# Performance work log

Measured on AMD Instinct MI355X. Metric: run time of the kernel, lower is better.

The kernel has to match this reference:

```python
"""Hybrid decoder trunk: 2 layers of a parallel-branch (Griffin-style gated merge) block with
stick-breaking attention and forgetting (FoX) attention, followed by a PEER product-key
single-neuron expert FFN and a Gemma-3n-style gated per-layer input embedding.

Inputs:
  x  (BATCH, SEQ, D_MODEL) float32 residual stream
  p  (DEPTH, BATCH, SEQ, PLE_DIM) float32 per-layer input embeddings
  plus per-layer parameters stacked along a leading DEPTH axis.
Output: (BATCH, SEQ, D_MODEL) after the final RMSNorm.
"""
import jax, jax.numpy as jnp
from jax import lax
import numpy as np

D_MODEL = 2048
BATCH = 4
SEQ = 4096
DEPTH = 2

HEAD_DIM = 128
N_HEADS_SB = 8
N_HEADS_FOX = 8
WIDTH_SB = N_HEADS_SB * HEAD_DIM
WIDTH_FOX = N_HEADS_FOX * HEAD_DIM
Q_BLOCK = 128
PEER_HEADS = 8
PEER_KEYS = 128
PEER_TOPK = 16
PEER_HALF = 128
PEER_QDIM = 2 * PEER_HALF
N_EXPERTS = PEER_KEYS * PEER_KEYS
TOKEN_CHUNK = 128
PLE_DIM = 256
EPS = 1e-6

IN_SIZES = [WIDTH_SB, WIDTH_SB, WIDTH_SB,
            WIDTH_FOX, WIDTH_FOX, WIDTH_FOX,
            N_HEADS_FOX,
            D_MODEL, D_MODEL]
IN_COLS = sum(IN_SIZES)
IN_SPLITS = [int(c) for c in np.cumsum(IN_SIZES)[:-1]]


def _rmsnorm(t, g):
    t32 = t.astype(jnp.float32)
    y = t32 * lax.rsqrt(jnp.mean(t32 * t32, axis=-1, keepdims=True) + EPS)
    return (y * g.astype(jnp.float32)).astype(t.dtype)


def _heads(t, n_heads):
    b, s, _ = t.shape
    return t.reshape(b, s, n_heads, HEAD_DIM).transpose(0, 2, 1, 3)


def _blocks(t):
    b, h, s = t.shape[:3]
    t = t.reshape(b, h, s // Q_BLOCK, Q_BLOCK, *t.shape[3:])
    return jnp.moveaxis(t, 2, 0)


def _unblocks(o):
    nb, b, h, q, hd = o.shape
    return o.transpose(1, 0, 3, 2, 4).reshape(b, nb * q, h * hd)


def stick_breaking_attention(q, k, v):
    """A[t,s] = beta_ts * prod_{s<j<t}(1-beta_tj), beta = sigmoid(q.k/sqrt(d)), s < t."""
    s_len = q.shape[2]
    scale = HEAD_DIM ** -0.5
    k32 = k.astype(jnp.float32)
    v32 = v.astype(jnp.float32)
    spos = jnp.arange(s_len)

    def block(args):
        qb, start = args
        z = jnp.einsum('bhqd,bhkd->bhqk', qb.astype(jnp.float32), k32) * scale
        tpos = start + jnp.arange(Q_BLOCK)
        strict = spos[None, :] < tpos[:, None]
        log_1m = jnp.where(strict, jax.nn.log_sigmoid(-z), 0.0)
        after = lax.cumsum(log_1m, axis=3, reverse=True) - log_1m
        a = jnp.where(strict, jnp.exp(jax.nn.log_sigmoid(z) + after), 0.0)
        return jnp.einsum('bhqk,bhkd->bhqd', a, v32)

    starts = jnp.arange(s_len // Q_BLOCK, dtype=jnp.int32) * Q_BLOCK
    o = lax.map(block, (_blocks(q), starts))
    return _unblocks(o).astype(v.dtype)


def forgetting_attention(q, k, v, log_f):
    """Softmax attention with logit[t,s] += F[t] - F[s], F = cumsum(log f), s <= t."""
    s_len = q.shape[2]
    scale = HEAD_DIM ** -0.5
    k32 = k.astype(jnp.float32)
    v32 = v.astype(jnp.float32)
    f_cum = jnp.cumsum(log_f, axis=2)
    spos = jnp.arange(s_len)

    def block(args):
        qb, fq, start = args
        z = (jnp.einsum('bhqd,bhkd->bhqk', qb.astype(jnp.float32), k32) * scale
             + fq[..., :, None] - f_cum[:, :, None, :])
        tpos = start + jnp.arange(Q_BLOCK)
        causal = spos[None, :] <= tpos[:, None]
        w = jax.nn.softmax(jnp.where(causal, z, -jnp.inf), axis=-1)
        return jnp.einsum('bhqk,bhkd->bhqd', w, v32)

    starts = jnp.arange(s_len // Q_BLOCK, dtype=jnp.int32) * Q_BLOCK
    o = lax.map(block, (_blocks(q), _blocks(f_cum), starts))
    return _unblocks(o).astype(v.dtype)


def peer_ffn(xn, w_query, sub_keys, expert_u, expert_v):
    """PEER: product-key retrieval of single-neuron experts, 8 heads x top-16."""
    b, s, d = xn.shape
    q = (xn @ w_query).astype(jnp.float32).reshape(b, s, PEER_HEADS, 2, PEER_HALF)
    scores = jnp.einsum('bshpc,hpkc->bshpk', q, sub_keys.astype(jnp.float32))
    s1, i1 = lax.top_k(scores[..., 0, :], PEER_TOPK)
    s2, i2 = lax.top_k(scores[..., 1, :], PEER_TOPK)
    cand_s = (s1[..., :, None] + s2[..., None, :]).reshape(b, s, PEER_HEADS, PEER_TOPK * PEER_TOPK)
    cand_i = (i1[..., :, None] * PEER_KEYS + i2[..., None, :]).reshape(b, s, PEER_HEADS, PEER_TOPK * PEER_TOPK)
    top_s, pos = lax.top_k(cand_s, PEER_TOPK)
    idx = jnp.take_along_axis(cand_i, pos, axis=-1)
    gate = jax.nn.softmax(top_s, axis=-1).astype(xn.dtype)

    n_chunks = (b * s) // TOKEN_CHUNK
    xc = xn.reshape(n_chunks, TOKEN_CHUNK, d)
    ic = idx.reshape(n_chunks, TOKEN_CHUNK, PEER_HEADS, PEER_TOPK)
    gc = gate.reshape(n_chunks, TOKEN_CHUNK, PEER_HEADS, PEER_TOPK)

    def chunk(args):
        xb, ib, gb = args
        hidden = jax.nn.gelu(jnp.einsum('chkd,cd->chk', expert_u[ib], xb), approximate=False)
        return jnp.einsum('chk,chkd->cd', gb * hidden, expert_v[ib])

    out = lax.map(chunk, (xc, ic, gc))
    return out.reshape(b, s, d)


def setup_inputs(seed: int = 0) -> dict:
    key = jax.random.key(seed)
    ks = jax.random.split(key, 20)

    def nrm(k, shape, scale):
        return jax.random.normal(k, shape, jnp.float32) * scale

    return {
        "x": nrm(ks[0], (BATCH, SEQ, D_MODEL), 1.0),
        "p": nrm(ks[1], (DEPTH, BATCH, SEQ, PLE_DIM), 1.0),
        "norm_mix_g": 1.0 + nrm(ks[2], (DEPTH, D_MODEL), 0.02),
        "w_in": nrm(ks[3], (DEPTH, D_MODEL, IN_COLS), D_MODEL ** -0.5),
        "b_forget": jnp.linspace(1.0, 5.0, N_HEADS_FOX, dtype=jnp.float32)[None, :]
                    + nrm(ks[4], (DEPTH, N_HEADS_FOX), 0.1),
        "w_branch_sb": nrm(ks[5], (DEPTH, WIDTH_SB, D_MODEL), WIDTH_SB ** -0.5),
        "w_branch_fox": nrm(ks[6], (DEPTH, WIDTH_FOX, D_MODEL), WIDTH_FOX ** -0.5),
        "w_out": nrm(ks[7], (DEPTH, D_MODEL, D_MODEL), D_MODEL ** -0.5),
        "norm_ffn_g": 1.0 + nrm(ks[8], (DEPTH, D_MODEL), 0.02),
        "w_query": nrm(ks[9], (DEPTH, D_MODEL, PEER_HEADS * PEER_QDIM), D_MODEL ** -0.5),
        "sub_keys": nrm(ks[10], (DEPTH, PEER_HEADS, 2, PEER_KEYS, PEER_HALF), PEER_HALF ** -0.5),
        "expert_u": nrm(ks[11], (DEPTH, N_EXPERTS, D_MODEL), D_MODEL ** -0.5),
        "expert_v": nrm(ks[12], (DEPTH, N_EXPERTS, D_MODEL), (PEER_HEADS * PEER_TOPK) ** -0.5),
        "norm_ple_g": 1.0 + nrm(ks[13], (DEPTH, D_MODEL), 0.02),
        "w_ple": nrm(ks[14], (DEPTH, PLE_DIM, D_MODEL), PLE_DIM ** -0.5),
        "w_ple_gate": nrm(ks[15], (DEPTH, D_MODEL, D_MODEL), D_MODEL ** -0.5),
        "final_norm_g": 1.0 + nrm(ks[16], (D_MODEL,), 0.02),
    }


def reference(x, p, norm_mix_g, w_in, b_forget, w_branch_sb, w_branch_fox, w_out,
              norm_ffn_g, w_query, sub_keys, expert_u, expert_v,
              norm_ple_g, w_ple, w_ple_gate, final_norm_g):
    h = x
    for i in range(DEPTH):
        xn = _rmsnorm(h, norm_mix_g[i])
        proj = xn @ w_in[i]
        q_sb, k_sb, v_sb, q_fx, k_fx, v_fx, f_logit, g_sb, g_fx = jnp.split(proj, IN_SPLITS, axis=-1)

        o_sb = stick_breaking_attention(_heads(q_sb, N_HEADS_SB), _heads(k_sb, N_HEADS_SB),
                                        _heads(v_sb, N_HEADS_SB))
        log_f = jax.nn.log_sigmoid(f_logit.astype(jnp.float32)
                                   + b_forget[i].astype(jnp.float32)).transpose(0, 2, 1)
        o_fx = forgetting_attention(_heads(q_fx, N_HEADS_FOX), _heads(k_fx, N_HEADS_FOX),
                                    _heads(v_fx, N_HEADS_FOX), log_f)

        merged = (jax.nn.sigmoid(g_sb) * (o_sb @ w_branch_sb[i])
                  + jax.nn.sigmoid(g_fx) * (o_fx @ w_branch_fox[i]))
        h = h + merged @ w_out[i]

        h = h + peer_ffn(_rmsnorm(h, norm_ffn_g[i]), w_query[i], sub_keys[i], expert_u[i], expert_v[i])

        ple_gate = jax.nn.sigmoid(_rmsnorm(h, norm_ple_g[i]) @ w_ple_gate[i])
        h = h + ple_gate * (p[i] @ w_ple[i])
    return _rmsnorm(h, final_norm_g)
```

## Files before the change

### kernel.hip

```cpp
#include <hip/hip_runtime.h>
#include <hip/hip_cooperative_groups.h>
#include <cstdio>
#include <cstdint>
namespace cg = cooperative_groups;

#ifndef MK_SPLIT
#define MK_SPLIT 0
#endif

#define LAS __attribute__((address_space(3)))
typedef unsigned short bf16_t;
typedef short bf16x8 __attribute__((ext_vector_type(8)));
typedef float f32x4 __attribute__((ext_vector_type(4)));
typedef float f32x16 __attribute__((ext_vector_type(16)));
typedef unsigned u32x4 __attribute__((ext_vector_type(4)));
typedef unsigned u32x2 __attribute__((ext_vector_type(2)));
typedef __bf16 bf16v2 __attribute__((ext_vector_type(2)));
typedef float f32x2 __attribute__((ext_vector_type(2)));
typedef float v16f __attribute__((ext_vector_type(16)));
typedef float v32f __attribute__((ext_vector_type(32)));
typedef unsigned v6u __attribute__((ext_vector_type(6)));
#ifndef PEER_FP4
#define PEER_FP4 1
#endif
constexpr int ROWB = PEER_FP4 ? 1024 : 1536;

constexpr int M = 16384, DM = 2048, SEQ = 4096, NB = 4, NH = 8, HD = 128, DEPTH = 2;
constexpr int INC = 10248;
constexpr int PLE = 256;
constexpr int NEXP = 16384;
constexpr float LOG2E = 1.4426950408889634f;
constexpr float QSCALE = 0.08838834764831845f * 1.4426950408889634f;
constexpr float EPS = 1e-6f;
constexpr int NWAVES = 8, NTHREADS = 512;
constexpr int LDS_BYTES = 147456;

__device__ __forceinline__ unsigned cvt_pk_bf16(float lo, float hi) { unsigned r; asm volatile("v_cvt_pk_bf16_f32 %0, %1, %2" : "=v"(r) : "v"(lo), "v"(hi)); return r; }
__device__ __forceinline__ u32x4 pack8(f32x4 a, f32x4 b) { u32x4 w; w.x = cvt_pk_bf16(a[0], a[1]); w.y = cvt_pk_bf16(a[2], a[3]); w.z = cvt_pk_bf16(b[0], b[1]); w.w = cvt_pk_bf16(b[2], b[3]); return w; }
__device__ __forceinline__ float bflo(unsigned w) { return __builtin_bit_cast(float, w << 16); }
__device__ __forceinline__ float bfhi(unsigned w) { return __builtin_bit_cast(float, w & 0xffff0000u); }
__device__ __forceinline__ float sigmoidf_(float x) { return __builtin_amdgcn_rcpf(1.f + __builtin_amdgcn_exp2f(-x * LOG2E)); }
__device__ __forceinline__ float wave_sum(float v) {
#pragma unroll
    for (int o = 1; o < 64; o <<= 1) v += __shfl_xor(v, o);
    return v;
}

namespace pg8 {
constexpr int BM = 256, BK = 64, HALF = 128, HTB = HALF * BK * 2, STAGE_BYTES = 8 * HTB, NXCD = 8, WGM = 8;
__host__ __device__ __forceinline__ int lds_byte(int r, int c) { const int st = (r >> 4) * 2 + (c >> 5), rr = r & 15, cc = c & 31, ob = rr * 64 + cc * 2; return st * 1024 + (ob ^ (((ob >> 9) & 1) << 5)); }
__host__ __device__ __forceinline__ void stage_rc(int b, int& R, int& C) { const int st = b / 1024, sb = b % 1024, swz = sb ^ (((sb >> 9) & 1) << 5); R = (st >> 1) * 16 + swz / 64; C = (st & 1) * 32 + (swz % 64) / 2; }
__host__ __device__ __forceinline__ int perm32(int rho) { const int n = rho >> 4, i = rho & 15; return 8 * (i >> 2) + 4 * n + (i & 3); }

struct Unit { int pm, pn, aux; const char* a; const char* b; };
struct Tiles {
    int nM, nN, nwg, G, c;
    __device__ void init(int nM_, int nN_, int G_, int c_) { nM = nM_; nN = nN_; nwg = nM * nN; G = G_; c = c_; }
    __device__ bool tile(int i, int& pm, int& pn) const {
        const long L = (long)i * G + c; if (L >= nwg) return false;
        int wgid = (int)L; { const int q = nwg / NXCD, r = nwg % NXCD, xcd = wgid % NXCD, off = wgid / NXCD; wgid = (xcd < r ? xcd * (q + 1) : r * (q + 1) + (xcd - r) * q) + off; }
        const int nig = WGM * nN, gid = wgid / nig, fm = gid * WGM, gsz = (nM - fm) < WGM ? (nM - fm) : WGM;
        pm = fm + ((wgid % nig) % gsz); pn = (wgid % nig) / gsz; return true;
    }
};

template <class Epi, class Sched>
__device__ __forceinline__ void gemm_phase(LAS unsigned char* lds, const int lda, const int ldb, const int K, const Sched& S, const Epi& E) {
    int tid = threadIdx.x; asm volatile("" : "+v"(tid));
    const int wid = __builtin_amdgcn_readfirstlane(tid >> 6), lane = tid & 63, wr = wid >> 2, wc = wid & 3, fr = lane & 15, fq = lane >> 4;
    int Kv = K; asm volatile("" : "+s"(Kv));
    const int nt = Kv / BK;
    unsigned voffA[2], voffB[2];
#pragma unroll
    for (int i = 0; i < 2; ++i) { int R, C; stage_rc(tid * 16 + i * 8192, R, C); const int Rb = (R & ~31) + perm32(R & 31);
        voffA[i] = (unsigned)(R * lda + C) * 2u; voffB[i] = (unsigned)(Rb * ldb + C) * 2u; }
    const size_t kstep = (size_t)(BK * 2);
    const size_t hstepA = (size_t)HALF * lda * 2, hstepB = (size_t)HALF * ldb * 2;
    const unsigned ldsw = (unsigned)wid * 1024u;
    const int aoff = lds_byte(wr * 64 + fr, fq * 8), boff = lds_byte(wc * 32 + fr, fq * 8);
#define PG8_SA(b, h) (((b) * 2 + (h)) * HTB)
#define PG8_SB(b, h) ((4 + (b) * 2 + (h)) * HTB)
#define PG8_STAGE(bufoff, gbase, voff) do { _Pragma("unroll") for (int _i = 0; _i < 2; ++_i) \
        __builtin_amdgcn_global_load_lds((const unsigned*)((const char*)(gbase) + (voff)[_i]), (LAS unsigned*)(lds + (bufoff) + ldsw + _i * 8192), 16, 0, 0); } while (0)
#define PG8_LDA(dst, b, h) do { _Pragma("unroll") for (int m = 0; m < 4; ++m) _Pragma("unroll") for (int k = 0; k < 2; ++k) dst[m][k] = *(const LAS bf16x8*)(lds + PG8_SA(b, h) + aoff + m * 2048 + k * 1024); } while (0)
#define PG8_LDB(dst, b, h) do { _Pragma("unroll") for (int n = 0; n < 2; ++n) _Pragma("unroll") for (int k = 0; k < 2; ++k) dst[n][k] = *(const LAS bf16x8*)(lds + PG8_SB(b, h) + boff + n * 2048 + k * 1024); } while (0)
#define PG8_MMA(ai, bj, At, Bt) do { __builtin_amdgcn_s_setprio(1); _Pragma("unroll") for (int m = 0; m < 4; ++m) _Pragma("unroll") for (int n = 0; n < 2; ++n) _Pragma("unroll") for (int k = 0; k < 2; ++k) \
        acc[ai][bj][m][n] = __builtin_amdgcn_mfma_f32_16x16x32_bf16(Bt[n][k], At[m][k], acc[ai][bj][m][n], 0, 0, 0); __builtin_amdgcn_s_setprio(0); } while (0)
#define PG8_WAIT_V(n) asm volatile("s_waitcnt vmcnt(" #n ")" ::: "memory")
#define PG8_WAIT_L(n) asm volatile("s_waitcnt lgkmcnt(" #n ")" ::: "memory")
#define PG8_BAR __builtin_amdgcn_s_barrier()
#define PG8_SCHED __builtin_amdgcn_sched_barrier(0)
    Unit cur, nxt; int ui = 0;
    if (!S.next(0, cur)) return;
    f32x4 acc[2][2][4][2];
#pragma unroll
    for (int a = 0; a < 2; ++a)
#pragma unroll
        for (int b = 0; b < 2; ++b)
#pragma unroll
            for (int m = 0; m < 4; ++m)
#pragma unroll
                for (int n = 0; n < 2; ++n) acc[a][b][m][n] = (f32x4){0.f, 0.f, 0.f, 0.f};
    bf16x8 At[4][2], B0[2][2], B1[2][2];
    const char* cA = cur.a; const char* cB = cur.b;
    PG8_STAGE(PG8_SB(0, 0), cB, voffB); PG8_STAGE(PG8_SB(0, 1), cB + hstepB, voffB); PG8_STAGE(PG8_SA(0, 0), cA, voffA); PG8_STAGE(PG8_SA(0, 1), cA + hstepA, voffA);
    if (wr == 1) PG8_BAR;
    PG8_WAIT_V(2); PG8_BAR;
    PG8_STAGE(PG8_SB(1, 0), cB + kstep, voffB); PG8_STAGE(PG8_SA(1, 0), cA + kstep, voffA); PG8_STAGE(PG8_SB(1, 1), cB + hstepB + kstep, voffB);
    PG8_WAIT_V(6); PG8_BAR;
    for (;;) {
        const bool has_next = S.next(ui + 1, nxt);
        const char* nA = has_next ? nxt.a : cA; const char* nB = has_next ? nxt.b : cB;
        for (int t = 0; t < nt; t += 2) {
            const bool last = (t == nt - 2);
            const char* a1 = cA + (size_t)(t + 1) * kstep;
            const char* a2 = last ? nA : cA + (size_t)(t + 2) * kstep; const char* b2 = last ? nB : cB + (size_t)(t + 2) * kstep;
            const char* a3 = a2 + kstep; const char* b3 = b2 + kstep;
            PG8_LDB(B0, 0, 0); PG8_LDB(B1, 0, 1); PG8_SCHED; PG8_LDA(At, 0, 0); PG8_STAGE(PG8_SA(1, 1), a1 + hstepA, voffA);
            PG8_WAIT_V(8); PG8_WAIT_L(0); PG8_BAR; PG8_MMA(0, 0, At, B0); PG8_MMA(0, 1, At, B1); PG8_BAR; PG8_SCHED;
            PG8_LDA(At, 0, 1); PG8_STAGE(PG8_SB(0, 0), b2, voffB); PG8_STAGE(PG8_SB(0, 1), b2 + hstepB, voffB); PG8_STAGE(PG8_SA(0, 0), a2, voffA);
            PG8_WAIT_V(8); PG8_WAIT_L(0); PG8_BAR; PG8_MMA(1, 0, At, B0); PG8_MMA(1, 1, At, B1); PG8_BAR; PG8_SCHED;
            PG8_LDB(B0, 1, 0); PG8_LDB(B1, 1, 1); PG8_SCHED; PG8_LDA(At, 1, 0); PG8_STAGE(PG8_SA(0, 1), a2 + hstepA, voffA);
            PG8_WAIT_V(8); PG8_WAIT_L(0); PG8_BAR; PG8_MMA(0, 0, At, B0); PG8_MMA(0, 1, At, B1); PG8_BAR; PG8_SCHED;
            PG8_LDA(At, 1, 1); PG8_STAGE(PG8_SB(1, 0), b3, voffB); PG8_STAGE(PG8_SB(1, 1), b3 + hstepB, voffB); PG8_STAGE(PG8_SA(1, 0), a3, voffA);
            PG8_WAIT_V(8); PG8_WAIT_L(0); PG8_BAR; PG8_MMA(1, 0, At, B0); PG8_MMA(1, 1, At, B1); PG8_BAR; PG8_SCHED;
        }
        if (wr == 0) PG8_BAR;
        E(acc, cur, wr, wc, fr, fq);
        if (!has_next) break;
#pragma unroll
        for (int a = 0; a < 2; ++a)
#pragma unroll
            for (int b = 0; b < 2; ++b)
#pragma unroll
                for (int m = 0; m < 4; ++m)
#pragma unroll
                    for (int n = 0; n < 2; ++n) acc[a][b][m][n] = (f32x4){0.f, 0.f, 0.f, 0.f};
        cur = nxt; cA = nA; cB = nB; ++ui;
        if (wr == 1) PG8_BAR;
    }
    PG8_WAIT_V(0);
    PG8_BAR;
#undef PG8_SA
#undef PG8_SB
#undef PG8_STAGE
#undef PG8_LDA
#undef PG8_LDB
#undef PG8_MMA
#undef PG8_WAIT_V
#undef PG8_WAIT_L
#undef PG8_BAR
#undef PG8_SCHED
}

struct SchedSimple {
    Tiles t; const char* A; const char* B; size_t astride, bstride;
    __device__ bool next(int i, Unit& u) const { if (!t.tile(i, u.pm, u.pn)) return false; u.aux = 0; u.a = A + (size_t)u.pm * astride; u.b = B + (size_t)u.pn * bstride; return true; }
};
struct SchedTwoPass {
    Tiles t; const char* A0; const char* A1; const char* B0; const char* B1; size_t astride, bstride;
    __device__ bool next(int i, Unit& u) const { if (!t.tile(i >> 1, u.pm, u.pn)) return false; u.aux = i & 1;
        u.a = (u.aux ? A1 : A0) + (size_t)u.pm * astride; u.b = (u.aux ? B1 : B0) + (size_t)u.pn * bstride; return true; }
};
struct SchedWeff {
    Tiles t; const char* A; const char* B; size_t astride, bstride;
    __device__ bool next(int i, Unit& u) const { if (!t.tile(i, u.pm, u.pn)) return false; u.aux = 0; u.a = A + (size_t)u.pm * astride; u.b = B + (size_t)u.pn * bstride + (size_t)u.pm * 512; return true; }
};

#define EPI_BEGIN { const int row0 = u.pm * 256 + wr * 64 + fr, col0 = u.pn * 256 + wc * 32 + 8 * fq; \
    _Pragma("unroll") for (int ai = 0; ai < 2; ++ai) _Pragma("unroll") for (int m = 0; m < 4; ++m) _Pragma("unroll") for (int bj = 0; bj < 2; ++bj) { \
        int row = row0 + ai * 128 + m * 16; const int col = col0 + bj * 128; asm volatile("" : "+v"(row)); f32x4 v0 = acc[ai][bj][m][0], v1 = acc[ai][bj][m][1];
#define EPI_END } }
typedef const f32x4 (&AccRef)[2][2][4][2];

struct Epi1 {
    bf16_t *QS, *KS, *QF, *KF, *VTS, *VTF, *G;
    __device__ __forceinline__ void operator()(AccRef acc, const Unit& u, int wr, int wc, int fr, int fq) const {
        const int pn = u.pn;
        if (pn >= 24) {
            EPI_BEGIN { f32x4 a, b;
#pragma unroll
                for (int e = 0; e < 4; ++e) { a[e] = sigmoidf_(v0[e]); b[e] = sigmoidf_(v1[e]); }
                *(u32x4*)(G + (size_t)row * 4096 + (col - 6144)) = pack8(a, b); } EPI_END
        } else {
            const int t = pn >> 2;
            if (t == 2 || t == 5) {
                bf16_t* VT = (t == 2) ? VTS : VTF;
                EPI_BEGIN { const int c = col - t * 1024; const int hh = c >> 7, d = c & 127; const int b = row >> 12, s = row & 4095;
                    bf16_t* p = VT + ((size_t)((b * 8 + hh) * 128 + d)) * SEQ + s; const u32x4 w = pack8(v0, v1);
                    p[0] = (bf16_t)(w.x & 0xffff); p[SEQ] = (bf16_t)(w.x >> 16); p[2 * SEQ] = (bf16_t)(w.y & 0xffff); p[3 * SEQ] = (bf16_t)(w.y >> 16);
                    p[4 * SEQ] = (bf16_t)(w.z & 0xffff); p[5 * SEQ] = (bf16_t)(w.z >> 16); p[6 * SEQ] = (bf16_t)(w.w & 0xffff); p[7 * SEQ] = (bf16_t)(w.w >> 16); } EPI_END
            } else {
                bf16_t* dst = (t == 0) ? QS : (t == 1) ? KS : (t == 3) ? QF : KF; const float sc = (t == 0 || t == 3) ? QSCALE : 1.f;
                EPI_BEGIN { *(u32x4*)(dst + (size_t)row * 1024 + (col - t * 1024)) = pack8(v0 * sc, v1 * sc); } EPI_END
            }
        }
    }
};
struct EpiBf16Plain { bf16_t* O; int ldc;
    __device__ __forceinline__ void operator()(AccRef acc, const Unit& u, int wr, int wc, int fr, int fq) const {
        EPI_BEGIN { *(u32x4*)(O + (size_t)row * ldc + col) = pack8(v0, v1); } EPI_END } };
struct EpiWeff { bf16_t* O; const float* gain;
    __device__ __forceinline__ void operator()(AccRef acc, const Unit& u, int wr, int wc, int fr, int fq) const {
        EPI_BEGIN { const f32x4 g0 = *(const f32x4*)(gain + col), g1 = *(const f32x4*)(gain + col + 4); *(u32x4*)(O + (size_t)row * DM + col) = pack8(v0 * g0, v1 * g1); } EPI_END } };
struct Epi2 { const bf16_t* G; float* T1; bf16_t* MG;
    __device__ __forceinline__ void operator()(AccRef acc, const Unit& u, int wr, int wc, int fr, int fq) const {
        if (u.aux == 0) {
            EPI_BEGIN { const u32x4 gv = *(const u32x4*)(G + (size_t)row * 4096 + col);
                f32x4 a = {bflo(gv.x), bfhi(gv.x), bflo(gv.y), bfhi(gv.y)}, b = {bflo(gv.z), bfhi(gv.z), bflo(gv.w), bfhi(gv.w)};
                float* tp = T1 + (size_t)row * DM + col; *(f32x4*)tp = v0 * a; *(f32x4*)(tp + 4) = v1 * b; } EPI_END
        } else {
            EPI_BEGIN { const u32x4 gv = *(const u32x4*)(G + (size_t)row * 4096 + 2048 + col);
                f32x4 a = {bflo(gv.x), bfhi(gv.x), bflo(gv.y), bfhi(gv.y)}, b = {bflo(gv.z), bfhi(gv.z), bflo(gv.w), bfhi(gv.w)};
                const float* tp = T1 + (size_t)row * DM + col; const f32x4 t0 = *(const f32x4*)tp, t1 = *(const f32x4*)(tp + 4);
                *(u32x4*)(MG + (size_t)row * DM + col) = pack8(t0 + v0 * a, t1 + v1 * b); } EPI_END
        }
    } };
struct Epi3 { const float* HIN; float* HOUT; bf16_t* XB; float* RS;
    __device__ __forceinline__ void operator()(AccRef acc, const Unit& u, int wr, int wc, int fr, int fq) const {
        const int row0 = u.pm * 256 + wr * 64 + fr, col0 = u.pn * 256 + wc * 32 + 8 * fq;
#pragma unroll
        for (int ai = 0; ai < 2; ++ai)
#pragma unroll
            for (int m = 0; m < 4; ++m) {
                int row = row0 + ai * 128 + m * 16; asm volatile("" : "+v"(row));
                float ssq = 0.f;
#pragma unroll
                for (int bj = 0; bj < 2; ++bj) {
                    const int col = col0 + bj * 128;
                    const float* ip = HIN + (size_t)row * DM + col; float* op = HOUT + (size_t)row * DM + col;
                    const f32x4 h0 = *(const f32x4*)ip + acc[ai][bj][m][0], h1 = *(const f32x4*)(ip + 4) + acc[ai][bj][m][1];
                    *(f32x4*)op = h0; *(f32x4*)(op + 4) = h1;
                    *(u32x4*)(XB + (size_t)row * DM + col) = pack8(h0, h1);
                    ssq += (h0[0] * h0[0] + h0[1] * h0[1]) + (h0[2] * h0[2] + h0[3] * h0[3]) + (h1[0] * h1[0] + h1[1] * h1[1]) + (h1[2] * h1[2] + h1[3] * h1[3]);
                }
                ssq += __shfl_xor(ssq, 16); ssq += __shfl_xor(ssq, 32);
                if (fq == 0) (void)__hip_atomic_fetch_add(RS + row, ssq, __ATOMIC_RELAXED, __HIP_MEMORY_SCOPE_AGENT);
            }
    } };
struct EpiF32 { float* O; const float* RS;
    __device__ __forceinline__ void operator()(AccRef acc, const Unit& u, int wr, int wc, int fr, int fq) const {
        EPI_BEGIN { const float rstd = __builtin_amdgcn_rsqf(RS[row] * (1.f / DM) + EPS); float* op = O + (size_t)row * DM + col; *(f32x4*)op = v0 * rstd; *(f32x4*)(op + 4) = v1 * rstd; } EPI_END } };
struct Epi10 { float* H; const bf16_t* PE;
    __device__ __forceinline__ void operator()(AccRef acc, const Unit& u, int wr, int wc, int fr, int fq) const {
        EPI_BEGIN { const u32x4 pv = *(const u32x4*)(PE + (size_t)row * DM + col);
            f32x4 a = {bflo(pv.x), bfhi(pv.x), bflo(pv.y), bfhi(pv.y)}, b = {bflo(pv.z), bfhi(pv.z), bflo(pv.w), bfhi(pv.w)};
            f32x4 s0, s1;
#pragma unroll
            for (int e = 0; e < 4; ++e) { s0[e] = sigmoidf_(v0[e]); s1[e] = sigmoidf_(v1[e]); }
            float* hp = H + (size_t)row * DM + col; const f32x4 h0 = *(const f32x4*)hp, h1 = *(const f32x4*)(hp + 4);
            *(f32x4*)hp = h0 + s0 * a; *(f32x4*)(hp + 4) = h1 + s1 * b; } EPI_END } };
}

namespace att {
constexpr int KP = 272, VP = 144, KTB = 64 * KP, VTB = 128 * VP, BUFB = KTB + VTB;
constexpr int F2_OFF = 2 * BUFB, FLAG_OFF = F2_OFF + 16384, WT_OFF = FLAG_OFF + 64;
constexpr float NEG_INF = -__builtin_inff();
constexpr float DEAD = -160.f;

#define MFMA32(a, b, c) __builtin_amdgcn_mfma_f32_32x32x16_bf16((a), (b), (c), 0, 0, 0)

template <bool FOX>
__device__ __forceinline__ void item(LAS unsigned char* lds, const bf16_t* Qp, const bf16_t* __restrict__ Kp, const bf16_t* __restrict__ VTp, bf16_t* Op,
                                     const float* __restrict__ LF, const int b, const int h, const int qb) {
    int tid = threadIdx.x; asm volatile("" : "+v"(tid));
    const int wave = __builtin_amdgcn_readfirstlane(tid >> 6), lane = tid & 63, g = lane >> 5, ql = lane & 31;
    const int q0 = qb * 256, myrow0 = q0 + wave * 32, myq = myrow0 + ql;
    const size_t tokbase = (size_t)b * SEQ;
    const bf16_t* Kg = Kp + tokbase * 1024 + h * 128;
// ... 88 lines not shown
            } else {
                float y2[16];
#pragma unroll
                for (int c = 0; c < 2; ++c) {
                    const f32x4 fa = *(LAS const f32x4*)(F2 + sp0 + 16 * c), fb = *(LAS const f32x4*)(F2 + sp0 + 16 * c + 4);
#pragma unroll
                    for (int e = 0; e < 4; ++e) { y2[8 * c + e] = s[8 * c + e] - fa[e]; y2[8 * c + 4 + e] = s[8 * c + 4 + e] - fb[e]; }
                }
                if (need_mask) {
#pragma unroll
                    for (int i = 0; i < 16; ++i) y2[i] = (sp0 + 16 * (i >> 3) + (i & 7) <= myq) ? y2[i] : NEG_INF;
                }
                float bm = y2[0];
#pragma unroll
                for (int i = 1; i < 16; ++i) bm = fmaxf(bm, y2[i]);
                bm = fmaxf(bm, __shfl_xor(bm, 32));
                const float mn = fmaxf(m_run, bm);
                const float ms = (mn == NEG_INF) ? 0.f : mn;
                const float alpha = __builtin_amdgcn_exp2f(m_run - ms);
                float rs = 0.f;
#pragma unroll
                for (int i = 0; i < 16; ++i) { pr[i] = __builtin_amdgcn_exp2f(y2[i] - ms); rs += pr[i]; }
                l_run = l_run * alpha + rs; m_run = mn;
                if (__builtin_amdgcn_ballot_w64(alpha != 1.f) != 0ull) {
#pragma unroll
                    for (int d = 0; d < 4; ++d)
#pragma unroll
                        for (int i = 0; i < 16; ++i) o[d][i] *= alpha;
                }
            }
            bf16x8 pc0, pc1;
            { const u32x4 w0 = pack8((f32x4){pr[0], pr[1], pr[2], pr[3]}, (f32x4){pr[4], pr[5], pr[6], pr[7]});
              const u32x4 w1 = pack8((f32x4){pr[8], pr[9], pr[10], pr[11]}, (f32x4){pr[12], pr[13], pr[14], pr[15]});
              pc0 = __builtin_bit_cast(bf16x8, w0); pc1 = __builtin_bit_cast(bf16x8, w1); }
            { LAS const unsigned char* vb = buf + voff + kb2 * 64;
#pragma unroll
              for (int d = 0; d < 4; ++d) {
                  const bf16x8 vf0 = *(LAS const bf16x8*)(vb + d * 32 * VP), vf1 = *(LAS const bf16x8*)(vb + d * 32 * VP + 32);
                  o[d] = MFMA32(vf0, pc0, o[d]); o[d] = MFMA32(vf1, pc1, o[d]);
              } }
        }
        if (!FOX) { const int dead = (__builtin_amdgcn_ballot_w64(carry < DEAD) == ~0ull) ? 1 : 0; if (lane == 0) flags[cur * 8 + wave] = dead; }
        if (kt > 0) ATT_STORE(cur ^ 1);
        __syncthreads();
    }
    if (FOX) {
        const float lt = l_run + __shfl_xor(l_run, 32);
        const float inv = 1.f / lt;
#pragma unroll
        for (int d = 0; d < 4; ++d)
#pragma unroll
            for (int i = 0; i < 16; ++i) o[d][i] *= inv;
    }
    { bf16_t* op = Op + (tokbase + myq) * 1024 + h * 128 + 4 * g;
#pragma unroll
      for (int d = 0; d < 4; ++d)
#pragma unroll
          for (int a = 0; a < 4; ++a) {
              u32x2 w; w.x = cvt_pk_bf16(o[d][4 * a], o[d][4 * a + 1]); w.y = cvt_pk_bf16(o[d][4 * a + 2], o[d][4 * a + 3]);
              *(u32x2*)(op + 32 * d + 8 * a) = w;
          } }
#undef ATT_LOAD
#undef ATT_STORE
}
}

namespace peer {
__device__ __forceinline__ unsigned ord_key(float f) { const unsigned u = __builtin_bit_cast(unsigned, f); return (u & 0x80000000u) ? ~u : (u | 0x80000000u); }
__device__ __forceinline__ float ord_val(unsigned k) { const unsigned u = (k & 0x80000000u) ? (k & 0x7fffffffu) : ~k; return __builtin_bit_cast(float, u); }
template <int C> __device__ __forceinline__ unsigned dppu(unsigned v) { return (unsigned)__builtin_amdgcn_update_dpp(0, (int)v, C, 0xF, 0xF, false); }
template <int C> __device__ __forceinline__ float dppf(float v) { return __builtin_bit_cast(float, __builtin_amdgcn_update_dpp(0, __builtin_bit_cast(int, v), C, 0xF, 0xF, false)); }
__device__ __forceinline__ unsigned umax_(unsigned a, unsigned b) { return a > b ? a : b; }
#ifndef PEER_NO_DPP
__device__ __forceinline__ unsigned rowmax_u(unsigned v) { v = umax_(v, dppu<0x128>(v)); v = umax_(v, dppu<0x124>(v)); v = umax_(v, dppu<0x122>(v)); v = umax_(v, dppu<0x121>(v)); return v; }
__device__ __forceinline__ float rowsum_f(float v) { v += dppf<0x128>(v); v += dppf<0x124>(v); v += dppf<0x122>(v); v += dppf<0x121>(v); return v; }
#else
__device__ __forceinline__ unsigned rowmax_u(unsigned v) { v = umax_(v, (unsigned)__shfl_xor((int)v, 8)); v = umax_(v, (unsigned)__shfl_xor((int)v, 4)); v = umax_(v, (unsigned)__shfl_xor((int)v, 2)); v = umax_(v, (unsigned)__shfl_xor((int)v, 1)); return v; }
__device__ __forceinline__ float rowsum_f(float v) { v += __shfl_xor(v, 8); v += __shfl_xor(v, 4); v += __shfl_xor(v, 2); v += __shfl_xor(v, 1); return v; }
#endif

__device__ __forceinline__ float dot8(u32x4 a, u32x4 b, float d) {
#pragma unroll
#ifdef PEER_FDOT2
    for (int t = 0; t < 4; ++t) d = __builtin_amdgcn_fdot2_f32_bf16(__builtin_bit_cast(bf16v2, a[t]), __builtin_bit_cast(bf16v2, b[t]), d, false);
#else
    for (int t = 0; t < 4; ++t) { d += bflo(a[t]) * bflo(b[t]); d += bfhi(a[t]) * bfhi(b[t]); }
#endif
    return d;
}

__device__ __forceinline__ void token(LAS unsigned char* wlds, const float* __restrict__ SC, const bf16_t* __restrict__ XIN, bf16_t* XN, float* H, const unsigned char* __restrict__ EU, const unsigned char* __restrict__ EV, const float* __restrict__ SU, const float* __restrict__ SV, const float* __restrict__ RS, const int m, const int lane_in, const bool dry = false) {
    int lane = lane_in; asm volatile("" : "+v"(lane));
    LAS int* widx = (LAS int*)wlds;
    LAS float* wgate = (LAS float*)(wlds + 512);
    LAS float* wcoef = (LAS float*)(wlds + 1024);
    const int r = lane >> 4, l16 = lane & 15, pp = r & 1;
#pragma unroll 1
    for (int rd = 0; rd < 4; ++rd) {
        const float* sp = SC + (size_t)m * 2048 + (4 * rd + r) * 128 + l16 * 8;
        const f32x4 a = *(const f32x4*)sp, c = *(const f32x4*)(sp + 4);
        unsigned key[8];
#pragma unroll
        for (int e = 0; e < 4; ++e) { key[e] = (ord_key(a[e]) & ~0xFFu) | (unsigned)(255 - (l16 * 8 + e)); key[4 + e] = (ord_key(c[e]) & ~0xFFu) | (unsigned)(255 - (l16 * 8 + 4 + e)); }
#define PEER_CE(i, j) { const unsigned hi_ = umax_(key[i], key[j]), lo_ = key[i] < key[j] ? key[i] : key[j]; key[i] = hi_; key[j] = lo_; }
        PEER_CE(0, 1) PEER_CE(2, 3) PEER_CE(4, 5) PEER_CE(6, 7) PEER_CE(0, 2) PEER_CE(1, 3) PEER_CE(4, 6) PEER_CE(5, 7) PEER_CE(1, 2) PEER_CE(5, 6) PEER_CE(0, 4) PEER_CE(3, 7)
        PEER_CE(1, 5) PEER_CE(2, 6) PEER_CE(1, 4) PEER_CE(3, 6) PEER_CE(2, 4) PEER_CE(3, 5) PEER_CE(3, 4)
#undef PEER_CE
// ... 294 lines not shown
__device__ __forceinline__ void rms_rows_to_bf16(const float* __restrict__ hsrc, bf16_t* XN, int gw, int NGW, int lane) {
    for (int m = gw; m < M; m += NGW) {
        const float* hr = hsrc + (size_t)m * DM + 4 * lane;
        f32x4 v[8]; float ss = 0.f;
#pragma unroll
        for (int j = 0; j < 8; ++j) { v[j] = *(const f32x4*)(hr + 256 * j); ss += (v[j][0] * v[j][0] + v[j][1] * v[j][1]) + (v[j][2] * v[j][2] + v[j][3] * v[j][3]); }
        const float rstd = __builtin_amdgcn_rsqf(wave_sum(ss) * (1.f / DM) + EPS);
        u32x2* xo = (u32x2*)(XN + (size_t)m * DM) + lane;
#pragma unroll
        for (int j = 0; j < 8; ++j) { v[j] = v[j] * rstd; u32x2 w; w.x = cvt_pk_bf16(v[j][0], v[j][1]); w.y = cvt_pk_bf16(v[j][2], v[j][3]); xo[64 * j] = w; }
    }
}

__global__ void __launch_bounds__(NTHREADS, 2) fwd_kernel(Args args) {
    extern __shared__ __attribute__((aligned(16))) unsigned char lds_raw[];
    LAS unsigned char* lds = (LAS unsigned char*)lds_raw;
    cg::grid_group grid = cg::this_grid();
    const int lo = args.ph_lo, hi = args.ph_hi;
    volatile LAS unsigned* bst = (volatile LAS unsigned*)(lds + LDS_BYTES - 64);
    if (threadIdx.x < 2) bst[threadIdx.x] = 0u;
    __syncthreads();
    const XcdBarrier xbar = xcd_barrier_post((unsigned*)(args.ws + WS_CTL), bst);
#ifndef ONLY_PHASE
#define ONLY_PHASE -1
#endif
#define PH_EN(k) (ONLY_PHASE < 0 || ONLY_PHASE == (k))
#define RUN(p) (lo <= (p) && (p) < hi)
#ifndef REP_SYNC
#define REP_SYNC 1
#endif
#define SEAM(p) do { if ((p) + 1 < hi) { for (int rs_ = 0; rs_ < REP_SYNC; ++rs_) { if (MK_SPLIT == 0 && (p) != 0) xcd_barrier(xbar); else { asm volatile("s_waitcnt vmcnt(0)" ::: "memory"); grid.sync(); } } } } while (0)

#pragma unroll 1
    for (int Lc = 0; Lc < DEPTH; ++Lc) {
        const int P = Lc * 9;

        if (PH_EN(0) && RUN(P + 0)) {
#ifndef REP_P0
#define REP_P0 1
#endif
          for (int rep = 0; rep < REP_P0; ++rep) {
            PH_BEGIN
            const float* g_mix = INP(2, DM); const float* w_in = INP(3, (size_t)DM * INC);
            {
                const float* w_bsb = INP(5, (size_t)1024 * DM); const float* w_bfx = INP(6, (size_t)1024 * DM); const float* w_out = INP(7, (size_t)DM * DM);
                const float* g_ple = INP(13, DM); const float* w_ple = INP(14, (size_t)PLE * DM); const float* w_pg = INP(15, (size_t)DM * DM);
                bf16_t *W1T = WSP(bf16_t, WS_W1T), *WBS = WSP(bf16_t, WS_WBS), *WBF = WSP(bf16_t, WS_WBF), *WOT = WSP(bf16_t, WS_WOT), *WPGT = WSP(bf16_t, WS_WPGT), *WPLT = WSP(bf16_t, WS_WPLT);
                LAS float* scr = (LAS float*)(lds + wave * 16384);
                constexpr int I_IN = 32 * 320, I_B = 16 * 64, I_O = 32 * 64, I_PL = 4 * 64;
                constexpr int NITEMS = I_IN + 2 * I_B + 2 * I_O + I_PL;
                for (int itn = gw; itn < NITEMS; itn += NGW) {
                    int r = itn;
                    if (r < I_IN) { const int kb = r / 320, nb = r % 320, n0 = 32 * nb; transpose_item(w_in, INC, n0 + (n0 >= 6144 ? 8 : 0), 64 * kb, g_mix, W1T, DM, n0, scr, lane); continue; } r -= I_IN;
                    if (r < I_B) { const int kb = r / 64, nb = r % 64; transpose_item(w_bsb, DM, 32 * nb, 64 * kb, nullptr, WBS, 1024, 32 * nb, scr, lane); continue; } r -= I_B;
                    if (r < I_B) { const int kb = r / 64, nb = r % 64; transpose_item(w_bfx, DM, 32 * nb, 64 * kb, nullptr, WBF, 1024, 32 * nb, scr, lane); continue; } r -= I_B;
                    if (r < I_O) { const int kb = r / 64, nb = r % 64; transpose_item(w_out, DM, 32 * nb, 64 * kb, nullptr, WOT, DM, 32 * nb, scr, lane); continue; } r -= I_O;
                    if (r < I_O) { const int kb = r / 64, nb = r % 64; transpose_item(w_pg, DM, 32 * nb, 64 * kb, g_ple, WPGT, DM, 32 * nb, scr, lane); continue; } r -= I_O;
                    { const int kb = r / 64, nb = r % 64; transpose_item(w_ple, DM, 32 * nb, 64 * kb, nullptr, WPLT, PLE, 32 * nb, scr, lane); }
                }
            }
            {
                const float* g_ffn = INP(8, DM); const float* sub_keys = INP(10, (size_t)16 * 128 * 128);
                bf16_t* SKP = WSP(bf16_t, WS_SKP);
                const size_t gt = (size_t)bid * NTHREADS + tid, ngt = (size_t)G * NTHREADS;
                convert_flat(INP(9, (size_t)DM * DM), WSP(bf16_t, WS_WQB), (size_t)DM * DM / 8, nullptr, gt, ngt);
                { const float* eu = INP(11, (size_t)NEXP * DM); const float* ev = INP(12, (size_t)NEXP * DM);
#if PEER_FP4
                  for (int rr = gw; rr < 2 * NEXP; rr += NGW) { if (rr < NEXP) quant_row_fp4(eu, g_ffn, WSP(unsigned char, WS_EU), WSP(float, WS_SU), rr, lane); else quant_row_fp4(ev, nullptr, WSP(unsigned char, WS_EV), WSP(float, WS_SV), rr - NEXP, lane); } }
#else
                  LAS float* stage = (LAS float*)(lds + wave * 16384); LAS int* pos = (LAS int*)(lds + wave * 16384 + 8704); fp6_probe(pos, pos);
                  for (int rr = gw; rr < 2 * NEXP; rr += NGW) { if (rr < NEXP) quant_row_fp6(eu, g_ffn, WSP(unsigned char, WS_EU), WSP(float, WS_SU), rr, lane, stage, pos); else quant_row_fp6(ev, nullptr, WSP(unsigned char, WS_EV), WSP(float, WS_SV), rr - NEXP, lane, stage, pos); } }
#endif
                convert_flat(INP(1, (size_t)M * PLE), WSP(bf16_t, WS_PB), (size_t)M * PLE / 8, nullptr, gt, ngt);
                for (size_t i = gt; i < (size_t)M; i += ngt) WSP(float, WS_RS)[i] = 0.f;
                for (size_t i = gt; i < (size_t)2048 * 256 / 8; i += ngt) {
                    const int n = (int)(i >> 5), c8 = (int)(i & 31) * 8, pp = (n >> 7) & 1;
                    u32x4 o = {0u, 0u, 0u, 0u};
                    if ((c8 >> 7) == pp) { const float* sp = sub_keys + (size_t)n * 128 + (c8 & 127); o = pack8(*(const f32x4*)sp, *(const f32x4*)(sp + 4)); }
                    *(u32x4*)(SKP + (size_t)n * 256 + c8) = o;
                }
            }
            __syncthreads();
            {
                const float* h_in = (L == 0) ? args.in[0] : WSP(const float, WS_H);
                const float* b_f = INP(4, NH);
                bf16_t* XN = WSP(bf16_t, WS_XN); float* LF = WSP(float, WS_LF);
                LAS float* WF = (LAS float*)lds;
                for (int i = tid; i < 8 * DM; i += NTHREADS) { const int k = i >> 3, j = i & 7; WF[j * DM + k] = w_in[(size_t)k * INC + 6144 + j] * g_mix[k]; }
                __syncthreads();
                for (int m = gw; m < M; m += NGW) {
                    const float* hr = h_in + (size_t)m * DM + 4 * lane;
                    f32x4 v[8]; float ss = 0.f;
#pragma unroll
                    for (int j = 0; j < 8; ++j) { v[j] = *(const f32x4*)(hr + 256 * j); ss += (v[j][0] * v[j][0] + v[j][1] * v[j][1]) + (v[j][2] * v[j][2] + v[j][3] * v[j][3]); }
                    const float rstd = __builtin_amdgcn_rsqf(wave_sum(ss) * (1.f / DM) + EPS);
                    u32x2* xo = (u32x2*)(XN + (size_t)m * DM) + lane;
#pragma unroll
                    for (int j = 0; j < 8; ++j) { v[j] = v[j] * rstd; u32x2 w; w.x = cvt_pk_bf16(v[j][0], v[j][1]); w.y = cvt_pk_bf16(v[j][2], v[j][3]); xo[64 * j] = w; }
                    float myf = 0.f;
#pragma unroll
                    for (int hh = 0; hh < 8; ++hh) {
                        float d = 0.f;
#pragma unroll
                        for (int j = 0; j < 8; ++j) { const f32x4 w = *(const LAS f32x4*)(WF + hh * DM + 256 * j + 4 * lane); d += (v[j][0] * w[0] + v[j][1] * w[1]) + (v[j][2] * w[2] + v[j][3] * w[3]); }
                        d = wave_sum(d);
                        myf = (lane == hh) ? d : myf;
                    }
                    if (lane < 8) {
                        const float xx = myf + b_f[lane];
                        const float ls = fminf(xx, 0.f) - log1pf(__expf(-fabsf(xx)));
                        LF[(size_t)((m >> 12) * 8 + lane) * SEQ + (m & 4095)] = ls * LOG2E;
                    }
                }
            }
            __syncthreads();
          }
            SEAM(P + 0);
        }

        if (PH_EN(1) && RUN(P + 1)) {
#ifndef REP_P1
#define REP_P1 1
#endif
          for (int rep = 0; rep < REP_P1; ++rep) {
            { PH_BEGIN
              pg8::SchedSimple S; S.t.init(M / 256, 10240 / 256, G, bid); S.A = (const char*)WSP(bf16_t, WS_XN); S.B = (const char*)WSP(bf16_t, WS_W1T); S.astride = (size_t)256 * DM * 2; S.bstride = (size_t)256 * DM * 2;
              pg8::Epi1 E{WSP(bf16_t, WS_QS), WSP(bf16_t, WS_KS), WSP(bf16_t, WS_QF), WSP(bf16_t, WS_KF), WSP(bf16_t, WS_VTS), WSP(bf16_t, WS_VTF), WSP(bf16_t, WS_G)};
              pg8::gemm_phase(lds, DM, DM, DM, S, E); }
            { PH_BEGIN
              pg8::SchedWeff S; S.t.init(8, 8, G, bid); S.A = (const char*)WSP(bf16_t, WS_SKP); S.B = (const char*)WSP(bf16_t, WS_WQB); S.astride = (size_t)256 * 256 * 2; S.bstride = (size_t)256 * DM * 2;
              pg8::EpiWeff E{WSP(bf16_t, WS_WEFF), INP(8, DM)};
              pg8::gemm_phase(lds, 256, DM, 256, S, E); }
            { PH_BEGIN
              pg8::SchedSimple S; S.t.init(M / 256, 8, G, bid); S.A = (const char*)WSP(bf16_t, WS_PB); S.B = (const char*)WSP(bf16_t, WS_WPLT); S.astride = (size_t)256 * PLE * 2; S.bstride = (size_t)256 * PLE * 2;
              pg8::EpiBf16Plain E{WSP(bf16_t, WS_PE), DM};
              pg8::gemm_phase(lds, PLE, PLE, PLE, S, E); }
          }
            SEAM(P + 1);
        }

        if (PH_EN(2) && RUN(P + 2)) {
#ifndef REP_ATT
#define REP_ATT 1
#endif
          for (int rep = 0; rep < REP_ATT; ++rep) {
            { PH_BEGIN
              bf16_t *QF = WSP(bf16_t, WS_QF), *KF = WSP(bf16_t, WS_KF), *VTF = WSP(bf16_t, WS_VTF), *OF = WSP(bf16_t, WS_OF); const float* LF = WSP(const float, WS_LF);
              for (int w = bid; w < 256; w += G) {
                  const int bh = w >> 3, j = w & 7;
                  att::item<true>(lds, QF, KF, VTF, OF, LF, bh >> 3, bh & 7, 15 - j);
                  att::item<true>(lds, QF, KF, VTF, OF, LF, bh >> 3, bh & 7, j);
              } }
            { PH_BEGIN
              bf16_t *QS = WSP(bf16_t, WS_QS), *KS = WSP(bf16_t, WS_KS), *VTS = WSP(bf16_t, WS_VTS), *OS = WSP(bf16_t, WS_OS);
              for (int w = bid; w < 512; w += G) {
                  const int bh = w >> 4, qb = w & 15;
                  att::item<false>(lds, QS, KS, VTS, OS, nullptr, bh >> 3, bh & 7, qb);
              } }
          }
            SEAM(P + 2);
        }

        if (PH_EN(3) && RUN(P + 3)) {
#ifndef REP_P3
#define REP_P3 1
#endif
          for (int rep = 0; rep < REP_P3; ++rep) {
            PH_BEGIN
            pg8::SchedTwoPass S; S.t.init(M / 256, 8, G, bid); S.A0 = (const char*)WSP(bf16_t, WS_OS); S.A1 = (const char*)WSP(bf16_t, WS_OF); S.B0 = (const char*)WSP(bf16_t, WS_WBS); S.B1 = (const char*)WSP(bf16_t, WS_WBF);
            S.astride = (size_t)256 * 1024 * 2; S.bstride = (size_t)256 * 1024 * 2;
            pg8::Epi2 E{WSP(bf16_t, WS_G), WSP(float, WS_T1), WSP(bf16_t, WS_XN)};
            pg8::gemm_phase(lds, 1024, 1024, 1024, S, E);
          }
            SEAM(P + 3);
        }

        if (PH_EN(4) && RUN(P + 4)) {
            PH_BEGIN
            pg8::SchedSimple S; S.t.init(M / 256, 8, G, bid); S.A = (const char*)WSP(bf16_t, WS_XN); S.B = (const char*)WSP(bf16_t, WS_WOT); S.astride = (size_t)256 * DM * 2; S.bstride = (size_t)256 * DM * 2;
            pg8::Epi3 E{(L == 0) ? args.in[0] : WSP(const float, WS_H), WSP(float, WS_H), WSP(bf16_t, WS_QS)  , WSP(float, WS_RS)};
            pg8::gemm_phase(lds, DM, DM, DM, S, E);
            SEAM(P + 4);
        }


        if (PH_EN(6) && RUN(P + 6)) {
#ifndef REP_P6
#define REP_P6 1
#endif
          for (int rep = 0; rep < REP_P6; ++rep) {
            PH_BEGIN
            pg8::SchedSimple S; S.t.init(M / 256, 8, G, bid); S.A = (const char*)WSP(bf16_t, WS_QS); S.B = (const char*)WSP(bf16_t, WS_WEFF); S.astride = (size_t)256 * DM * 2; S.bstride = (size_t)256 * DM * 2;
            pg8::EpiF32 E{WSP(float, WS_T1), WSP(const float, WS_RS)};
            pg8::gemm_phase(lds, DM, DM, DM, S, E);
          }
            SEAM(P + 6);
        }

        if (PH_EN(7) && RUN(P + 7)) {
            PH_BEGIN
            LAS unsigned char* wl = lds + wave * 2048;
            const float* T1 = WSP(const float, WS_T1); bf16_t* XN = WSP(bf16_t, WS_XN); const bf16_t* XIN = WSP(const bf16_t, WS_QS); float* HB = WSP(float, WS_H); const unsigned char *EU = WSP(const unsigned char, WS_EU), *EV = WSP(const unsigned char, WS_EV); const float *SU = WSP(const float, WS_SU), *SV = WSP(const float, WS_SV), *RS = WSP(const float, WS_RS);
#ifdef REP_PEER
            for (int m = gw; m < M; m += NGW) peer::token(wl, T1, XIN, XN, HB, EU, EV, SU, SV, RS, m, lane, true);
#endif
            for (int m = gw; m < M; m += NGW) peer::token(wl, T1, XIN, XN, HB, EU, EV, SU, SV, RS, m, lane);
            SEAM(P + 7);
        }

        if (PH_EN(8) && RUN(P + 8)) {
            PH_BEGIN
            pg8::SchedSimple S; S.t.init(M / 256, 8, G, bid); S.A = (const char*)WSP(bf16_t, WS_XN); S.B = (const char*)WSP(bf16_t, WS_WPGT); S.astride = (size_t)256 * DM * 2; S.bstride = (size_t)256 * DM * 2;
            pg8::Epi10 E{WSP(float, WS_H), WSP(const bf16_t, WS_PE)};
            pg8::gemm_phase(lds, DM, DM, DM, S, E);
            SEAM(P + 8);
        }
    }
    if (PH_EN(9) && RUN(DEPTH * 9)) {
        const int Lc = 0;
        PH_BEGIN
        const float* gfin = args.in[16]; const float* HB = WSP(const float, WS_H);
        for (int m = gw; m < M; m += NGW) {
            const float* hr = HB + (size_t)m * DM + 4 * lane;
            f32x4 v[8]; float ss = 0.f;
#pragma unroll
// ... 39 lines not shown
```

Baseline: 5.156 ms.

## Fuse two branch GEMMs into one K=2048 GEMM with mid-loop gate rescale

The stick-breaking and FoX branch outputs are written side by side into one 2048-wide buffer, and their projection weights are concatenated along K. This replaces the two-pass GEMM that staged an fp32 partial result in a temporary buffer. Halfway through the K loop the accumulator is scaled by g_sb/g_fx, and the epilogue multiplies by g_fx. That gives g_sb*A + g_fx*B with no fp32 round trip through memory. In exchange it adds a reciprocal per element, clamps the gate with 1e-30 (small numerical risk), and puts an extra global gate load in the middle of the pipelined loop.

```diff
diff --git a/kernel.hip b/kernel.hip
--- a/kernel.hip
+++ b/kernel.hip
@@ -64,7 +64,7 @@
     }
 };
 
-template <class Epi, class Sched>
+template <class Epi, class Sched, bool HAS_MID = false>
 __device__ __forceinline__ void gemm_phase(LAS unsigned char* lds, const int lda, const int ldb, const int K, const Sched& S, const Epi& E) {
     int tid = threadIdx.x; asm volatile("" : "+v"(tid));
     const int wid = __builtin_amdgcn_readfirstlane(tid >> 6), lane = tid & 63, wr = wid >> 2, wc = wid & 3, fr = lane & 15, fq = lane >> 4;
@@ -113,6 +113,7 @@
         const char* nA = has_next ? nxt.a : cA; const char* nB = has_next ? nxt.b : cB;
         for (int t = 0; t < nt; t += 2) {
             const bool last = (t == nt - 2);
+            if constexpr (HAS_MID) { if (t == (nt >> 1)) E.mid(acc, cur, wr, wc, fr, fq); }
             const char* a1 = cA + (size_t)(t + 1) * kstep;
             const char* a2 = last ? nA : cA + (size_t)(t + 2) * kstep; const char* b2 = last ? nB : cB + (size_t)(t + 2) * kstep;
             const char* a3 = a2 + kstep; const char* b3 = b2 + kstep;
@@ -172,6 +173,7 @@
         int row = row0 + ai * 128 + m * 16; const int col = col0 + bj * 128; asm volatile("" : "+v"(row)); f32x4 v0 = acc[ai][bj][m][0], v1 = acc[ai][bj][m][1];
 #define EPI_END } }
 typedef const f32x4 (&AccRef)[2][2][4][2];
+typedef f32x4 (&AccMut)[2][2][4][2];
 
 struct Epi1 {
     bf16_t *QS, *KS, *QF, *KF, *VTS, *VTF, *G;
@@ -203,18 +205,31 @@
 struct EpiWeff { bf16_t* O; const float* gain;
     __device__ __forceinline__ void operator()(AccRef acc, const Unit& u, int wr, int wc, int fr, int fq) const {
         EPI_BEGIN { const f32x4 g0 = *(const f32x4*)(gain + col), g1 = *(const f32x4*)(gain + col + 4); *(u32x4*)(O + (size_t)row * DM + col) = pack8(v0 * g0, v1 * g1); } EPI_END } };
-struct Epi2 { const bf16_t* G; float* T1; bf16_t* MG;
+struct Epi2 { const bf16_t* G; bf16_t* MG;
+    __device__ __forceinline__ void mid(AccMut acc, const Unit& u, int wr, int wc, int fr, int fq) const {
+        const int row0 = u.pm * 256 + wr * 64 + fr, col0 = u.pn * 256 + wc * 32 + 8 * fq;
+#pragma unroll
+        for (int ai = 0; ai < 2; ++ai)
+#pragma unroll
+            for (int m = 0; m < 4; ++m)
+#pragma unroll
+                for (int bj = 0; bj < 2; ++bj) {
+                    int row = row0 + ai * 128 + m * 16; const int col = col0 + bj * 128; asm volatile("" : "+v"(row));
+                    const bf16_t* gp = G + (size_t)row * 4096 + col;
+                    const u32x4 g1 = *(const u32x4*)gp, g2 = *(const u32x4*)(gp + 2048);
+                    f32x4 ra, rb;
+#pragma unroll
+                    for (int t = 0; t < 2; ++t) {
+                        ra[2 * t] = bflo(g1[t]) * __builtin_amdgcn_rcpf(fmaxf(bflo(g2[t]), 1e-30f)); ra[2 * t + 1] = bfhi(g1[t]) * __builtin_amdgcn_rcpf(fmaxf(bfhi(g2[t]), 1e-30f));
+                        rb[2 * t] = bflo(g1[2 + t]) * __builtin_amdgcn_rcpf(fmaxf(bflo(g2[2 + t]), 1e-30f)); rb[2 * t + 1] = bfhi(g1[2 + t]) * __builtin_amdgcn_rcpf(fmaxf(bfhi(g2[2 + t]), 1e-30f));
+                    }
+                    acc[ai][bj][m][0] = acc[ai][bj][m][0] * ra; acc[ai][bj][m][1] = acc[ai][bj][m][1] * rb;
+                }
+    }
     __device__ __forceinline__ void operator()(AccRef acc, const Unit& u, int wr, int wc, int fr, int fq) const {
-        if (u.aux == 0) {
-            EPI_BEGIN { const u32x4 gv = *(const u32x4*)(G + (size_t)row * 4096 + col);
-                f32x4 a = {bflo(gv.x), bfhi(gv.x), bflo(gv.y), bfhi(gv.y)}, b = {bflo(gv.z), bfhi(gv.z), bflo(gv.w), bfhi(gv.w)};
-                float* tp = T1 + (size_t)row * DM + col; *(f32x4*)tp = v0 * a; *(f32x4*)(tp + 4) = v1 * b; } EPI_END
-        } else {
-            EPI_BEGIN { const u32x4 gv = *(const u32x4*)(G + (size_t)row * 4096 + 2048 + col);
-                f32x4 a = {bflo(gv.x), bfhi(gv.x), bflo(gv.y), bfhi(gv.y)}, b = {bflo(gv.z), bfhi(gv.z), bflo(gv.w), bfhi(gv.w)};
-                const float* tp = T1 + (size_t)row * DM + col; const f32x4 t0 = *(const f32x4*)tp, t1 = *(const f32x4*)(tp + 4);
-                *(u32x4*)(MG + (size_t)row * DM + col) = pack8(t0 + v0 * a, t1 + v1 * b); } EPI_END
-        }
+        EPI_BEGIN { const u32x4 gv = *(const u32x4*)(G + (size_t)row * 4096 + 2048 + col);
+            f32x4 a = {fmaxf(bflo(gv.x), 1e-30f), fmaxf(bfhi(gv.x), 1e-30f), fmaxf(bflo(gv.y), 1e-30f), fmaxf(bfhi(gv.y), 1e-30f)}, b = {fmaxf(bflo(gv.z), 1e-30f), fmaxf(bfhi(gv.z), 1e-30f), fmaxf(bflo(gv.w), 1e-30f), fmaxf(bfhi(gv.w), 1e-30f)};
+            *(u32x4*)(MG + (size_t)row * DM + col) = pack8(v0 * a, v1 * b); } EPI_END
     } };
 struct Epi3 { const float* HIN; float* HOUT; bf16_t* XB; float* RS;
     __device__ __forceinline__ void operator()(AccRef acc, const Unit& u, int wr, int wc, int fr, int fq) const {
@@ -409,7 +424,7 @@
 #pragma unroll
             for (int i = 0; i < 16; ++i) o[d][i] *= inv;
     }
-    { bf16_t* op = Op + (tokbase + myq) * 1024 + h * 128 + 4 * g;
+    { bf16_t* op = Op + (tokbase + myq) * 2048 + h * 128 + 4 * g;
 #pragma unroll
       for (int d = 0; d < 4; ++d)
 #pragma unroll
@@ -810,8 +825,8 @@
                 for (int itn = gw; itn < NITEMS; itn += NGW) {
                     int r = itn;
                     if (r < I_IN) { const int kb = r / 320, nb = r % 320, n0 = 32 * nb; transpose_item(w_in, INC, n0 + (n0 >= 6144 ? 8 : 0), 64 * kb, g_mix, W1T, DM, n0, scr, lane); continue; } r -= I_IN;
-                    if (r < I_B) { const int kb = r / 64, nb = r % 64; transpose_item(w_bsb, DM, 32 * nb, 64 * kb, nullptr, WBS, 1024, 32 * nb, scr, lane); continue; } r -= I_B;
-                    if (r < I_B) { const int kb = r / 64, nb = r % 64; transpose_item(w_bfx, DM, 32 * nb, 64 * kb, nullptr, WBF, 1024, 32 * nb, scr, lane); continue; } r -= I_B;
+                    if (r < I_B) { const int kb = r / 64, nb = r % 64; transpose_item(w_bsb, DM, 32 * nb, 64 * kb, nullptr, WBS, 2048, 32 * nb, scr, lane); continue; } r -= I_B;
+                    if (r < I_B) { const int kb = r / 64, nb = r % 64; transpose_item(w_bfx, DM, 32 * nb, 64 * kb, nullptr, WBS + 1024, 2048, 32 * nb, scr, lane); continue; } r -= I_B;
                     if (r < I_O) { const int kb = r / 64, nb = r % 64; transpose_item(w_out, DM, 32 * nb, 64 * kb, nullptr, WOT, DM, 32 * nb, scr, lane); continue; } r -= I_O;
                     if (r < I_O) { const int kb = r / 64, nb = r % 64; transpose_item(w_pg, DM, 32 * nb, 64 * kb, g_ple, WPGT, DM, 32 * nb, scr, lane); continue; } r -= I_O;
                     { const int kb = r / 64, nb = r % 64; transpose_item(w_ple, DM, 32 * nb, 64 * kb, nullptr, WPLT, PLE, 32 * nb, scr, lane); }
@@ -903,7 +918,7 @@
 #endif
           for (int rep = 0; rep < REP_ATT; ++rep) {
             { PH_BEGIN
-              bf16_t *QF = WSP(bf16_t, WS_QF), *KF = WSP(bf16_t, WS_KF), *VTF = WSP(bf16_t, WS_VTF), *OF = WSP(bf16_t, WS_OF); const float* LF = WSP(const float, WS_LF);
+              bf16_t *QF = WSP(bf16_t, WS_QF), *KF = WSP(bf16_t, WS_KF), *VTF = WSP(bf16_t, WS_VTF), *OF = WSP(bf16_t, WS_OS) + 1024; const float* LF = WSP(const float, WS_LF);
               for (int w = bid; w < 256; w += G) {
                   const int bh = w >> 3, j = w & 7;
                   att::item<true>(lds, QF, KF, VTF, OF, LF, bh >> 3, bh & 7, 15 - j);
@@ -925,10 +940,9 @@
 #endif
           for (int rep = 0; rep < REP_P3; ++rep) {
             PH_BEGIN
-            pg8::SchedTwoPass S; S.t.init(M / 256, 8, G, bid); S.A0 = (const char*)WSP(bf16_t, WS_OS); S.A1 = (const char*)WSP(bf16_t, WS_OF); S.B0 = (const char*)WSP(bf16_t, WS_WBS); S.B1 = (const char*)WSP(bf16_t, WS_WBF);
-            S.astride = (size_t)256 * 1024 * 2; S.bstride = (size_t)256 * 1024 * 2;
-            pg8::Epi2 E{WSP(bf16_t, WS_G), WSP(float, WS_T1), WSP(bf16_t, WS_XN)};
-            pg8::gemm_phase(lds, 1024, 1024, 1024, S, E);
+            pg8::SchedSimple S; S.t.init(M / 256, 8, G, bid); S.A = (const char*)WSP(bf16_t, WS_OS); S.B = (const char*)WSP(bf16_t, WS_WBS); S.astride = (size_t)256 * DM * 2; S.bstride = (size_t)256 * DM * 2;
+            pg8::Epi2 E{WSP(bf16_t, WS_G), WSP(bf16_t, WS_XN)};
+            pg8::gemm_phase<pg8::Epi2, pg8::SchedSimple, true>(lds, DM, DM, DM, S, E);
           }
             SEAM(P + 3);
         }
```

New measurement: 5.045 ms. 1.02x faster.
